# Kernel tuning notes

Hardware: AMD Instinct MI355X
Metric: run time of the kernel (lower is better)

The kernel has to match this reference:

```python
"""Two layers of a bidirectional hybrid encoder trunk with parallel head groups.

Each layer: adaLN-modulated input -> ONE combined projection whose columns are split into
[q | k | v] for 8 two-dimensional neighbourhood-attention heads and [u] for 4 multi-scale
centred pooling channel groups; the two head-group outputs are concatenated and passed through
ONE output projection, gated, and merged into the stream with a DeepNorm post-LayerNorm.
Then an adaLN-modulated squared-ReLU MLP with a DeepNorm post-LayerNorm.

Inputs:  x (BATCH, SEQ, D_MODEL) float32, c (BATCH, D_MODEL) float32, plus per-layer weights
         stacked on a leading DEPTH axis.
Output:  (BATCH, SEQ, D_MODEL)
"""
import jax, jax.numpy as jnp
from jax import lax
import numpy as np

D_MODEL = 1024
BATCH = 16
SEQ = 4096
DEPTH = 2

GRID_W = 64
ATTN_WIDTH = D_MODEL // 2
POOL_WIDTH = D_MODEL - ATTN_WIDTH
HEAD_DIM = 64
N_HEADS = ATTN_WIDTH // HEAD_DIM
WIN_H_MAX = 8
WIN_W = 16
POOL_WINDOWS = (2, 4, 8, 16)
N_POOL_GROUPS = len(POOL_WINDOWS)
POOL_GROUP = POOL_WIDTH // N_POOL_GROUPS
PROJ_WIDTH = 3 * ATTN_WIDTH + POOL_WIDTH
D_FF = 4 * D_MODEL
N_MOD = 6
DN_ALPHA = (2.0 * DEPTH) ** 0.25
DN_BETA = (8.0 * DEPTH) ** -0.25
LN_EPS = 1e-5


def layer_norm(x, g, b):
    xf = x.astype(jnp.float32)
    mu = jnp.mean(xf, axis=-1, keepdims=True)
    var = jnp.mean(jnp.square(xf - mu), axis=-1, keepdims=True)
    y = (xf - mu) * lax.rsqrt(var + LN_EPS)
    return (y * g.astype(jnp.float32) + b.astype(jnp.float32)).astype(x.dtype)


def neighborhood_attention(q, k, v, rpb):
    """q, k, v: (B, S, H, dh); rpb: (H, 2*WIN_H_MAX-1, 2*WIN_W-1). Returns (B, S, H*dh)."""
    b, s, h, dh = q.shape
    rows = s // GRID_W
    kh = min(WIN_H_MAX, rows)
    qg = q.reshape(b, rows, GRID_W, h, dh).transpose(1, 0, 3, 2, 4)
    kg = k.reshape(b, rows, GRID_W, h, dh).transpose(0, 3, 1, 2, 4)
    vg = v.reshape(b, rows, GRID_W, h, dh).transpose(0, 3, 1, 2, 4)
    col = np.arange(GRID_W)
    col_start = np.clip(col - WIN_W // 2, 0, GRID_W - WIN_W)
    col_idx = col_start[:, None] + np.arange(WIN_W)[None, :]
    col_rel = col_idx - col[:, None] + (WIN_W - 1)
    rpb_c = rpb[:, :, col_rel]
    scale = HEAD_DIM ** -0.5

    def row_block(args):
        r, q_r = args
        start = jnp.clip(r - kh // 2, 0, rows - kh)
        key_rows = start + jnp.arange(kh)
        k_win = jnp.take(jnp.take(kg, key_rows, axis=2), col_idx, axis=3)
        v_win = jnp.take(jnp.take(vg, key_rows, axis=2), col_idx, axis=3)
        bias = jnp.take(rpb_c, key_rows - r + (WIN_H_MAX - 1), axis=1)
        bias = bias.transpose(0, 2, 1, 3).astype(jnp.float32)
        sc = jnp.einsum('bhqd,bhrqcd->bhqrc', q_r * scale, k_win).astype(jnp.float32) + bias[None]
        p = jax.nn.softmax(sc.reshape(b, h, GRID_W, kh * WIN_W), axis=-1)
        p = p.reshape(b, h, GRID_W, kh, WIN_W).astype(v_win.dtype)
        return jnp.einsum('bhqrc,bhrqcd->bhqd', p, v_win)

    out = lax.map(row_block, (jnp.arange(rows), qg))
    return out.transpose(1, 0, 3, 2, 4).reshape(b, s, h * dh)


def multiscale_pool(u, w_pool, pool_scale):
    """u: (B, S, POOL_WIDTH). Group g: centred mean over POOL_WINDOWS[g] positions minus token,
    then per-group linear map and per-channel scale."""
    b, s, _ = u.shape
    uf = u.reshape(b, s, N_POOL_GROUPS, POOL_GROUP).astype(jnp.float32)
    csum = jnp.concatenate([jnp.zeros((b, 1, N_POOL_GROUPS, POOL_GROUP), jnp.float32),
                            jnp.cumsum(uf, axis=1)], axis=1)
    t = np.arange(s)[:, None]
    w = np.array(POOL_WINDOWS)[None, :]
    lo = np.clip(t - w // 2, 0, s)
    hi = np.clip(t - w // 2 + w, 0, s)
    g = np.arange(N_POOL_GROUPS)[None, :]
    window_sum = csum[:, hi, g] - csum[:, lo, g]
    count = (hi - lo).astype(np.float32)[None, :, :, None]
    mixed = (window_sum / count - uf).astype(u.dtype)
    y = jnp.einsum('bsgc,gcd->bsgd', mixed, w_pool).reshape(b, s, POOL_WIDTH)
    return y * pool_scale


def setup_inputs(seed: int = 0) -> dict:
    key = jax.random.key(seed)
    ks = jax.random.split(key, 20)
    f32 = jnp.float32
    x = jax.random.normal(ks[0], (BATCH, SEQ, D_MODEL), f32)
    c = jax.random.normal(ks[1], (BATCH, D_MODEL), f32)
    ln_in_g = 1.0 + 0.02 * jax.random.normal(ks[2], (D_MODEL,), f32)
    ln_in_b = 0.02 * jax.random.normal(ks[3], (D_MODEL,), f32)
    w_ada = 0.1 * D_MODEL ** -0.5 * jax.random.normal(ks[4], (DEPTH, D_MODEL, N_MOD * D_MODEL), f32)
    b_ada = 0.01 * jax.random.normal(ks[5], (DEPTH, N_MOD * D_MODEL), f32)
    col_scale = np.concatenate([np.ones(2 * ATTN_WIDTH, np.float32),
                                np.full(ATTN_WIDTH, DN_BETA, np.float32),
                                np.ones(POOL_WIDTH, np.float32)])
    w_in = D_MODEL ** -0.5 * jax.random.normal(ks[6], (DEPTH, D_MODEL, PROJ_WIDTH), f32) * col_scale
    rpb = 0.1 * jax.random.normal(ks[7], (DEPTH, N_HEADS, 2 * WIN_H_MAX - 1, 2 * WIN_W - 1), f32)
    w_pool = POOL_GROUP ** -0.5 * jax.random.normal(ks[8], (DEPTH, N_POOL_GROUPS, POOL_GROUP, POOL_GROUP), f32)
    pool_scale = 1.0 + 0.1 * jax.random.normal(ks[9], (DEPTH, POOL_WIDTH), f32)
    w_out = DN_BETA * D_MODEL ** -0.5 * jax.random.normal(ks[10], (DEPTH, ATTN_WIDTH + POOL_WIDTH, D_MODEL), f32)
    ln1_g = 1.0 + 0.02 * jax.random.normal(ks[11], (DEPTH, D_MODEL), f32)
    ln1_b = 0.02 * jax.random.normal(ks[12], (DEPTH, D_MODEL), f32)
    w_mlp1 = D_MODEL ** -0.5 * jax.random.normal(ks[13], (DEPTH, D_MODEL, D_FF), f32)
    w_mlp2 = DN_BETA * D_FF ** -0.5 * jax.random.normal(ks[14], (DEPTH, D_FF, D_MODEL), f32)
    ln2_g = 1.0 + 0.02 * jax.random.normal(ks[15], (DEPTH, D_MODEL), f32)
    ln2_b = 0.02 * jax.random.normal(ks[16], (DEPTH, D_MODEL), f32)
    return {"x": x, "c": c, "ln_in_g": ln_in_g, "ln_in_b": ln_in_b, "w_ada": w_ada, "b_ada": b_ada,
            "w_in": w_in, "rpb": rpb, "w_pool": w_pool, "pool_scale": pool_scale, "w_out": w_out,
            "ln1_g": ln1_g, "ln1_b": ln1_b, "w_mlp1": w_mlp1, "w_mlp2": w_mlp2,
            "ln2_g": ln2_g, "ln2_b": ln2_b}


def reference(x, c, ln_in_g, ln_in_b, w_ada, b_ada, w_in, rpb, w_pool, pool_scale, w_out,
              ln1_g, ln1_b, w_mlp1, w_mlp2, ln2_g, ln2_b):
    b, s, _ = x.shape
    x = layer_norm(x, ln_in_g, ln_in_b)
    c_act = jax.nn.silu(c)
    for l in range(DEPTH):
        mod = (c_act @ w_ada[l] + b_ada[l])[:, None, :]
        sh_a, sc_a, g_a, sh_m, sc_m, g_m = jnp.split(mod, N_MOD, axis=-1)

        h = x * (1.0 + sc_a) + sh_a
        proj = h @ w_in[l]
        q, k, v, u = jnp.split(proj, [ATTN_WIDTH, 2 * ATTN_WIDTH, 3 * ATTN_WIDTH], axis=-1)
        q = q.reshape(b, s, N_HEADS, HEAD_DIM)
        k = k.reshape(b, s, N_HEADS, HEAD_DIM)
        v = v.reshape(b, s, N_HEADS, HEAD_DIM)
        y_attn = neighborhood_attention(q, k, v, rpb[l])
        y_pool = multiscale_pool(u, w_pool[l], pool_scale[l])
        y = jnp.concatenate([y_attn, y_pool], axis=-1) @ w_out[l]
        x = layer_norm(DN_ALPHA * x + (1.0 + g_a) * y, ln1_g[l], ln1_b[l])

        h = x * (1.0 + sc_m) + sh_m
        f = jnp.square(jax.nn.relu(h @ w_mlp1[l])) @ w_mlp2[l]
        x = layer_norm(DN_ALPHA * x + (1.0 + g_m) * f, ln2_g[l], ln2_b[l])
    return x
```

## Files before the change

kernel.hip:

```cpp
#include <hip/hip_runtime.h>
#include <hip/hip_cooperative_groups.h>
#include <cstdio>
#include <cstdint>
namespace cg = cooperative_groups;

#define LAS __attribute__((address_space(3)))
typedef unsigned short bf16_t;
typedef short bf16x8 __attribute__((ext_vector_type(8)));
typedef float f32x4 __attribute__((ext_vector_type(4)));
typedef float f32x2 __attribute__((ext_vector_type(2)));
typedef unsigned u32x4 __attribute__((ext_vector_type(4)));
typedef unsigned u32x2 __attribute__((ext_vector_type(2)));

#ifndef PROBE_ATT
#define PROBE_ATT 0
#endif
#ifndef PROBE_P0
#define PROBE_P0 0
#endif
#ifndef PROBE_SYNC
#define PROBE_SYNC 0
#endif
#ifndef MK_MULTI
#define MK_MULTI 0
#endif

constexpr int BATCH = 16, SEQ = 4096, D = 1024, DEPTH = 2, M = BATCH * SEQ;
constexpr int PROJ = 2048, FF = 4096, NMOD = 6 * D, AW = 512;
constexpr int NHEAD = 8;
constexpr float LN_EPS = 1e-5f;
constexpr float DN_ALPHA = 1.41421356237309515f;
constexpr float LOG2E = 1.44269504088896341f;
constexpr float QSCALE = 0.125f * LOG2E;
constexpr int RPB_H = 15, RPB_W = 31, RPB_N = RPB_H * RPB_W;

constexpr size_t MiB = (size_t)1 << 20;
constexpr size_t WS_WIN = 0 * MiB;
constexpr size_t WS_WOUT = 8 * MiB;
constexpr size_t WS_W1 = 12 * MiB;
constexpr size_t WS_W2 = 28 * MiB;
constexpr size_t WS_MOD = 44 * MiB;
constexpr size_t WS_CTL = 46 * MiB;
constexpr size_t WS_X = 48 * MiB;
constexpr size_t WS_H = 304 * MiB;
constexpr size_t WS_F = 432 * MiB;
constexpr size_t WS_Q = 432 * MiB;
constexpr size_t WS_K = 496 * MiB;
constexpr size_t WS_VT = 560 * MiB;
constexpr size_t WS_U = 624 * MiB;
constexpr size_t WS_CAT = 688 * MiB;
constexpr size_t WS_END = 944 * MiB;

constexpr int LDS_BYTES = 147456;

namespace pg8 {
constexpr int BM = 256, BK = 64, HALF = 128, HTB = HALF * BK * 2, STAGE_BYTES = 8 * HTB, NXCD = 8, WGM = 8;
__host__ __device__ __forceinline__ int lds_byte(int r, int c) { const int st = (r >> 4) * 2 + (c >> 5), rr = r & 15, cc = c & 31, ob = rr * 64 + cc * 2; return st * 1024 + (ob ^ (((ob >> 9) & 1) << 5)); }
__host__ __device__ __forceinline__ void stage_rc(int b, int& R, int& C) { const int st = b / 1024, sb = b % 1024, swz = sb ^ (((sb >> 9) & 1) << 5); R = (st >> 1) * 16 + swz / 64; C = (st & 1) * 32 + (swz % 64) / 2; }
__host__ __device__ __forceinline__ int perm32(int rho) { const int n = rho >> 4, i = rho & 15; return 8 * (i >> 2) + 4 * n + (i & 3); }

struct Unit { int pm, pn; };
struct Gemm { const bf16_t* A; const bf16_t* Bt; int M, N, K; };

struct StaticOrder {
    int nM, nN, nwg, G, c;
    __device__ void init(int M_, int N_, int G_, int c_) { nM = M_ / BM; nN = N_ / BM; nwg = nM * nN; G = G_; c = c_; }
    __device__ bool next(int i, Unit& u) const {
        const long L = (long)i * G + c; if (L >= nwg) return false;
        int wgid = (int)L; { const int q = nwg / NXCD, r = nwg % NXCD, xcd = wgid % NXCD, off = wgid / NXCD; wgid = (xcd < r ? xcd * (q + 1) : r * (q + 1) + (xcd - r) * q) + off; }
        const int nig = WGM * nN, gid = wgid / nig, fm = gid * WGM, gsz = (nM - fm) < WGM ? (nM - fm) : WGM;
        u.pm = fm + ((wgid % nig) % gsz); u.pn = (wgid % nig) / gsz; return true;
    }
};

__device__ __forceinline__ unsigned cvt_pk_bf16(float lo, float hi) { unsigned r; asm volatile("v_cvt_pk_bf16_f32 %0, %1, %2" : "=v"(r) : "v"(lo), "v"(hi)); return r; }

struct EpiProj {
    static constexpr bool PERM = true, VSWAP = true;
    bf16_t* Q; bf16_t* Kb; bf16_t* Vt; bf16_t* U;
    __device__ __forceinline__ void operator()(const f32x4 (&acc)[2][2][4][2], const Unit& u, int wr, int wc, int fr, int fq) const {
        const int t = u.pn >> 1;
        if (t == 2) {
            const int dg0 = (u.pn & 1) * 256 + wr * 64 + fr; const int b = u.pm >> 4; const int s0 = (u.pm & 15) * 256 + wc * 32 + 8 * fq;
#pragma unroll
            for (int ai = 0; ai < 2; ++ai)
#pragma unroll
                for (int m = 0; m < 4; ++m) { bf16_t* rowp = Vt + (size_t)(b * 512 + dg0 + ai * HALF + m * 16) * SEQ + s0;
#pragma unroll
                    for (int bj = 0; bj < 2; ++bj) { const f32x4 v0 = acc[ai][bj][m][0], v1 = acc[ai][bj][m][1];
                        u32x4 w; w.x = cvt_pk_bf16(v0[0], v0[1]); w.y = cvt_pk_bf16(v0[2], v0[3]); w.z = cvt_pk_bf16(v1[0], v1[1]); w.w = cvt_pk_bf16(v1[2], v1[3]);
                        *(u32x4*)(rowp + bj * HALF) = w; } }
        } else {
            bf16_t* base = Q + (size_t)t * ((size_t)M * AW); const float sc = t == 0 ? QSCALE : 1.0f;
            const int row0 = u.pm * BM + wr * 64 + fr, col0 = (u.pn & 1) * 256 + wc * 32 + 8 * fq;
#pragma unroll
            for (int ai = 0; ai < 2; ++ai)
#pragma unroll
                for (int m = 0; m < 4; ++m) { bf16_t* rowp = base + (size_t)(row0 + ai * HALF + m * 16) * AW + col0;
#pragma unroll
                    for (int bj = 0; bj < 2; ++bj) { const f32x4 v0 = acc[ai][bj][m][0] * sc, v1 = acc[ai][bj][m][1] * sc;
                        u32x4 w; w.x = cvt_pk_bf16(v0[0], v0[1]); w.y = cvt_pk_bf16(v0[2], v0[3]); w.z = cvt_pk_bf16(v1[0], v1[1]); w.w = cvt_pk_bf16(v1[2], v1[3]);
                        *(u32x4*)(rowp + bj * HALF) = w; } }
        }
    }
};
struct EpiRelu2 {
    static constexpr bool PERM = true, VSWAP = false;
    bf16_t* O; int ldc;
    __device__ __forceinline__ void operator()(const f32x4 (&acc)[2][2][4][2], const Unit& u, int wr, int wc, int fr, int fq) const {
        const int row0 = u.pm * BM + wr * 64 + fr, col0 = u.pn * BM + wc * 32 + 8 * fq;
#pragma unroll
        for (int ai = 0; ai < 2; ++ai)
#pragma unroll
            for (int m = 0; m < 4; ++m) { bf16_t* rowp = O + (size_t)(row0 + ai * HALF + m * 16) * ldc + col0;
#pragma unroll
                for (int bj = 0; bj < 2; ++bj) { f32x4 v0 = acc[ai][bj][m][0], v1 = acc[ai][bj][m][1];
#pragma unroll
                    for (int j = 0; j < 4; ++j) { const float a = fmaxf(v0[j], 0.f), b = fmaxf(v1[j], 0.f); v0[j] = a * a; v1[j] = b * b; }
                    u32x4 w; w.x = cvt_pk_bf16(v0[0], v0[1]); w.y = cvt_pk_bf16(v0[2], v0[3]); w.z = cvt_pk_bf16(v1[0], v1[1]); w.w = cvt_pk_bf16(v1[2], v1[3]);
                    *(u32x4*)(rowp + bj * HALF) = w; } }
    }
};
struct EpiRes {
    static constexpr bool PERM = true, VSWAP = false;
    bf16_t* H; const float* mod; int sh_off, sc_off, g_off;
    __device__ __forceinline__ void operator()(const f32x4 (&acc)[2][2][4][2], const Unit& u, int wr, int wc, int fr, int fq) const {
        const int row0 = u.pm * BM + wr * 64 + fr, col0 = u.pn * BM + wc * 32 + 8 * fq; const int b = u.pm >> 4;
        const float* mb = mod + (size_t)b * NMOD + col0;
        f32x4 shv[2][2], aiv[2][2], g1v[2][2];
#pragma unroll
        for (int bj = 0; bj < 2; ++bj)
#pragma unroll
            for (int n = 0; n < 2; ++n) { shv[bj][n] = *(const f32x4*)(mb + sh_off + bj * HALF + 4 * n); const f32x4 s1 = *(const f32x4*)(mb + sc_off + bj * HALF + 4 * n) + 1.0f;
                aiv[bj][n] = (f32x4){DN_ALPHA / s1.x, DN_ALPHA / s1.y, DN_ALPHA / s1.z, DN_ALPHA / s1.w}; g1v[bj][n] = *(const f32x4*)(mb + g_off + bj * HALF + 4 * n) + 1.0f; }
#pragma unroll
        for (int ai = 0; ai < 2; ++ai)
#pragma unroll
            for (int m = 0; m < 4; ++m) { bf16_t* rowp = H + (size_t)(row0 + ai * HALF + m * 16) * D + col0;
#pragma unroll
                for (int bj = 0; bj < 2; ++bj) { const u32x4 hw = *(const u32x4*)(rowp + bj * HALF);
                    f32x4 h0, h1; h0.x = __builtin_bit_cast(float, hw.x << 16); h0.y = __builtin_bit_cast(float, hw.x & 0xffff0000u); h0.z = __builtin_bit_cast(float, hw.y << 16); h0.w = __builtin_bit_cast(float, hw.y & 0xffff0000u);
                    h1.x = __builtin_bit_cast(float, hw.z << 16); h1.y = __builtin_bit_cast(float, hw.z & 0xffff0000u); h1.z = __builtin_bit_cast(float, hw.w << 16); h1.w = __builtin_bit_cast(float, hw.w & 0xffff0000u);
                    const f32x4 z0 = (h0 - shv[bj][0]) * aiv[bj][0] + g1v[bj][0] * acc[ai][bj][m][0], z1 = (h1 - shv[bj][1]) * aiv[bj][1] + g1v[bj][1] * acc[ai][bj][m][1];
                    u32x4 w; w.x = cvt_pk_bf16(z0[0], z0[1]); w.y = cvt_pk_bf16(z0[2], z0[3]); w.z = cvt_pk_bf16(z1[0], z1[1]); w.w = cvt_pk_bf16(z1[2], z1[3]);
                    *(u32x4*)(rowp + bj * HALF) = w; }
                asm volatile("" ::: "memory"); }
    }
};

template <class Epi, bool ALIGN_EPI>
__device__ __forceinline__ void gemm_phase(LAS unsigned char* lds, const Gemm g, const StaticOrder& S, const Epi& E) {
    int tid = threadIdx.x; asm volatile("" : "+v"(tid));
    const int wid = __builtin_amdgcn_readfirstlane(tid >> 6), lane = tid & 63, wr = wid >> 2, wc = wid & 3, fr = lane & 15, fq = lane >> 4;
    const int K = g.K, nt = K / BK;
    unsigned voffA[2], voffB[2];
#pragma unroll
    for (int i = 0; i < 2; ++i) { int R, C; stage_rc(tid * 16 + i * 8192, R, C); const int Rb = Epi::PERM ? ((R & ~31) + perm32(R & 31)) : R;
        voffA[i] = (unsigned)(R * K + C) * 2u; voffB[i] = (unsigned)(Rb * K + C) * 2u; }
    const size_t kstep = (size_t)(BK * 2);
    const size_t hstep = (size_t)HALF * K * 2;
    const size_t tstep = 2 * hstep;
    const unsigned ldsw = (unsigned)wid * 1024u;
    const int aoff = lds_byte(wr * 64 + fr, fq * 8), boff = lds_byte(wc * 32 + fr, fq * 8);
#define PG8_SA(b, h) (((b) * 2 + (h)) * HTB)
#define PG8_SB(b, h) ((4 + (b) * 2 + (h)) * HTB)
#define PG8_STAGE(bufoff, gbase, voff) do { _Pragma("unroll") for (int _i = 0; _i < 2; ++_i) \
        __builtin_amdgcn_global_load_lds((const unsigned*)((const char*)(gbase) + (voff)[_i]), (LAS unsigned*)(lds + (bufoff) + ldsw + _i * 8192), 16, 0, 0); } while (0)
#define PG8_LDA(dst, b, h) do { _Pragma("unroll") for (int m = 0; m < 4; ++m) _Pragma("unroll") for (int k = 0; k < 2; ++k) dst[m][k] = *(const LAS bf16x8*)(lds + PG8_SA(b, h) + aoff + m * 2048 + k * 1024); } while (0)
#define PG8_LDB(dst, b, h) do { _Pragma("unroll") for (int n = 0; n < 2; ++n) _Pragma("unroll") for (int k = 0; k < 2; ++k) dst[n][k] = *(const LAS bf16x8*)(lds + PG8_SB(b, h) + boff + n * 2048 + k * 1024); } while (0)
#define PG8_MMA(ai, bj, At, Bt) do { __builtin_amdgcn_s_setprio(1); _Pragma("unroll") for (int m = 0; m < 4; ++m) _Pragma("unroll") for (int n = 0; n < 2; ++n) _Pragma("unroll") for (int k = 0; k < 2; ++k) \
        acc[ai][bj][m][n] = __builtin_amdgcn_mfma_f32_16x16x32_bf16(Bt[n][k], At[m][k], acc[ai][bj][m][n], 0, 0, 0); __builtin_amdgcn_s_setprio(0); } while (0)
#define PG8_WAIT_V(n) asm volatile("s_waitcnt vmcnt(" #n ")" ::: "memory")
#define PG8_WAIT_L(n) asm volatile("s_waitcnt lgkmcnt(" #n ")" ::: "memory")
#define PG8_BAR __builtin_amdgcn_s_barrier()
#define PG8_SCHED __builtin_amdgcn_sched_barrier(0)
#define PG8_PTRS(u, pa, pb) do { const bool _sw = Epi::VSWAP && (((u).pn >> 1) == 2); const char* _a = (const char*)g.A + (size_t)(u).pm * tstep; const char* _b = (const char*)g.Bt + (size_t)(u).pn * tstep; pa = _sw ? _b : _a; pb = _sw ? _a : _b; } while (0)
    Unit cur, nxt; int ui = 0;
    if (!S.next(0, cur)) return;
    f32x4 acc[2][2][4][2];
#pragma unroll
    for (int a = 0; a < 2; ++a)
#pragma unroll
        for (int b = 0; b < 2; ++b)
#pragma unroll
            for (int m = 0; m < 4; ++m)
// ... 201 lines not shown
            if (r < I_1) { transpose_item(a.w_mlp1 + (size_t)l * D * FF, FF, (bf16_t*)(ws + WS_W1) + (size_t)l * FF * D, D, scr, r / 128, r % 128, lane); continue; } r -= I_1;
            transpose_item(a.w_mlp2 + (size_t)l * FF * D, D, (bf16_t*)(ws + WS_W2) + (size_t)l * D * FF, FF, scr, r / 32, r % 32, lane);
        }
    }
}

template <bool SRC_BF16, bool OUT_F32>
__device__ __forceinline__ void ln_phase(const void* srcv, float* dstF, bf16_t* dstH, const float* g, const float* bt, const float* sc, const float* sh, int G, int bid, int tid) {
    asm volatile("" : "+v"(tid));
    const int lane = tid & 63, wave = tid >> 6;
    const int gw = bid * 8 + wave, NGW = G * 8;
    const int rpw = (M + NGW - 1) / NGW;
    const int r0 = gw * rpw, r1 = (r0 + rpw < M) ? r0 + rpw : M;
    if (r0 >= M) return;
    const int c0 = 8 * lane;
    f32x4 gv[4], bv[4], scv[4], shv[4];
#pragma unroll
    for (int j = 0; j < 4; ++j) { const int cj = c0 + (j >> 1) * 512 + (j & 1) * 4; gv[j] = *(const f32x4*)(g + cj); bv[j] = *(const f32x4*)(bt + cj); scv[j] = (f32x4){1.f, 1.f, 1.f, 1.f}; shv[j] = (f32x4){0.f, 0.f, 0.f, 0.f}; }
    int curb = -1;
    f32x4 v[4]; f32x4 nf[4]; u32x4 nb[2];
    if (SRC_BF16) { const bf16_t* p = (const bf16_t*)srcv + (size_t)r0 * D + c0; nb[0] = *(const u32x4*)p; nb[1] = *(const u32x4*)(p + 512); }
    else { const float* p = (const float*)srcv + (size_t)r0 * D + c0; nf[0] = *(const f32x4*)p; nf[1] = *(const f32x4*)(p + 4); nf[2] = *(const f32x4*)(p + 512); nf[3] = *(const f32x4*)(p + 516); }
    for (int r = r0; r < r1; ++r) {
        if (SRC_BF16) {
#pragma unroll
            for (int q = 0; q < 2; ++q) { v[2 * q].x = bflo(nb[q].x); v[2 * q].y = bfhi(nb[q].x); v[2 * q].z = bflo(nb[q].y); v[2 * q].w = bfhi(nb[q].y); v[2 * q + 1].x = bflo(nb[q].z); v[2 * q + 1].y = bfhi(nb[q].z); v[2 * q + 1].z = bflo(nb[q].w); v[2 * q + 1].w = bfhi(nb[q].w); }
        } else {
#pragma unroll
            for (int j = 0; j < 4; ++j) v[j] = nf[j];
        }
        if (r + 1 < r1) {
            if (SRC_BF16) { const bf16_t* p = (const bf16_t*)srcv + (size_t)(r + 1) * D + c0; nb[0] = *(const u32x4*)p; nb[1] = *(const u32x4*)(p + 512); }
            else { const float* p = (const float*)srcv + (size_t)(r + 1) * D + c0; nf[0] = *(const f32x4*)p; nf[1] = *(const f32x4*)(p + 4); nf[2] = *(const f32x4*)(p + 512); nf[3] = *(const f32x4*)(p + 516); }
        }
        const int b = r >> 12;
        if (!OUT_F32 && b != curb) { curb = b;
#pragma unroll
            for (int j = 0; j < 4; ++j) { const int cj = c0 + (j >> 1) * 512 + (j & 1) * 4; scv[j] = *(const f32x4*)(sc + (size_t)b * NMOD + cj) + 1.0f; shv[j] = *(const f32x4*)(sh + (size_t)b * NMOD + cj); } }
        float s = 0.f;
#pragma unroll
        for (int j = 0; j < 4; ++j) s += (v[j].x + v[j].y) + (v[j].z + v[j].w);
        const float mean = wave_sum(s) * (1.f / D); float s2 = 0.f;
#pragma unroll
        for (int j = 0; j < 4; ++j) { v[j] = v[j] - mean; s2 += (v[j].x * v[j].x + v[j].y * v[j].y) + (v[j].z * v[j].z + v[j].w * v[j].w); }
        const float rstd = 1.f / sqrtf(wave_sum(s2) * (1.f / D) + LN_EPS);
#pragma unroll
        for (int j = 0; j < 4; ++j) v[j] = v[j] * rstd * gv[j] + bv[j];
        if (OUT_F32) { float* p = dstF + (size_t)r * D + c0; *(f32x4*)p = v[0]; *(f32x4*)(p + 4) = v[1]; *(f32x4*)(p + 512) = v[2]; *(f32x4*)(p + 516) = v[3]; }
        else {
#pragma unroll
            for (int j = 0; j < 4; ++j) v[j] = v[j] * scv[j] + shv[j];
            bf16_t* p = dstH + (size_t)r * D + c0;
            u32x4 w0, w1; w0.x = pk2(v[0].x, v[0].y); w0.y = pk2(v[0].z, v[0].w); w0.z = pk2(v[1].x, v[1].y); w0.w = pk2(v[1].z, v[1].w);
            w1.x = pk2(v[2].x, v[2].y); w1.y = pk2(v[2].z, v[2].w); w1.z = pk2(v[3].x, v[3].y); w1.w = pk2(v[3].z, v[3].w);
            *(u32x4*)p = w0; *(u32x4*)(p + 512) = w1;
        }
    }
}

__device__ __forceinline__ void add8(float (&s)[8], const u32x4 w) { s[0] += bflo(w.x); s[1] += bfhi(w.x); s[2] += bflo(w.y); s[3] += bfhi(w.y); s[4] += bflo(w.z); s[5] += bfhi(w.z); s[6] += bflo(w.w); s[7] += bfhi(w.w); }
__device__ __forceinline__ void sub8(float (&s)[8], const u32x4 w) { s[0] -= bflo(w.x); s[1] -= bfhi(w.x); s[2] -= bflo(w.y); s[3] -= bfhi(w.y); s[4] -= bflo(w.z); s[5] -= bfhi(w.z); s[6] -= bflo(w.w); s[7] -= bfhi(w.w); }
template <int W>
__device__ __forceinline__ void pool_lane(const bf16_t* Ubc  , bf16_t* catc  , int T0) {
    constexpr int HW = W / 2, NL = 8 + W - 1;
    u32x4 raw[NL];
#pragma unroll
    for (int k = 0; k < NL; ++k) { const int tk = T0 - HW + k; const int tc = tk < 0 ? 0 : (tk > SEQ - 1 ? SEQ - 1 : tk); u32x4 v = *(const u32x4*)(Ubc + (size_t)tc * AW);
        if (tk != tc) v = (u32x4){0u, 0u, 0u, 0u}; raw[k] = v; }
    float sm[8];
#pragma unroll
    for (int e = 0; e < 8; ++e) sm[e] = 0.f;
#pragma unroll
    for (int k = 0; k < W; ++k) add8(sm, raw[k]);
#pragma unroll
    for (int o = 0; o < 8; ++o) {
        int lo = T0 + o - HW, hi = lo + W; lo = lo < 0 ? 0 : lo; hi = hi > SEQ ? SEQ : hi; const float ic = 1.0f / (float)(hi - lo);
        const u32x4 c = raw[o + HW];
        u32x4 w; w.x = pk2(sm[0] * ic - bflo(c.x), sm[1] * ic - bfhi(c.x)); w.y = pk2(sm[2] * ic - bflo(c.y), sm[3] * ic - bfhi(c.y));
        w.z = pk2(sm[4] * ic - bflo(c.z), sm[5] * ic - bfhi(c.z)); w.w = pk2(sm[6] * ic - bflo(c.w), sm[7] * ic - bfhi(c.w));
        *(u32x4*)(catc + (size_t)(T0 + o) * D) = w;
        if (o < 7) { add8(sm, raw[o + W]); sub8(sm, raw[o]); }
    }
}
__device__ __forceinline__ void attn_pool_phase(LAS unsigned char* lds, const bf16_t* Qb, const bf16_t* Kb, const bf16_t* Vt, const bf16_t* Ub, bf16_t* cat, const float* rpb_l, int G, int bid, int tid) {
    asm volatile("" : "+v"(tid));
    LAS float* tab = (LAS float*)lds;
    for (int i = tid; i < NHEAD * RPB_N; i += 512) tab[i] = rpb_l[i] * LOG2E;
    __syncthreads();
    const int lane = tid & 63, h = __builtin_amdgcn_readfirstlane(tid >> 6), q16 = lane & 15, g4 = lane >> 4;
    const LAS float* tabh = tab + h * RPB_N;
    const bool xl = (G == 256); const int nun = xl ? 4 : (BATCH * 64 + G - 1) / G;
    for (int k = 0; k < nun; ++k) {
        const int unit = xl ? ((bid & 7) * 128 + k * 32 + (bid >> 3)) : (bid + k * G);
        if (unit >= BATCH * 64) break;
        const int b = unit >> 6, r = unit & 63; const int rs = r < 4 ? 0 : (r > 60 ? 56 : r - 4);
        const size_t tok0 = (size_t)b * SEQ + r * 64;
#pragma unroll 1
        for (int j = 0; j < 4; ++j) {
            const int cb = (j == 0) ? 0 : (j == 1) ? 8 : (j == 2) ? 24 : 32;
            const int qc = 16 * j + q16; const int cs = qc < 8 ? 0 : (qc > 56 ? 48 : qc - 8);
            const bf16_t* qp = Qb + (tok0 + qc) * AW + h * 64 + g4 * 8;
            const bf16x8 q0 = *(const bf16x8*)qp, q1 = *(const bf16x8*)(qp + 32);
            bf16x8 kf[8][2][2];
            const bf16_t* kbase = Kb + ((size_t)b * SEQ + rs * 64 + cb + (q16 >> 2) * 8 + (q16 & 3)) * AW + h * 64 + g4 * 8;
#pragma unroll
            for (int i = 0; i < 8; ++i)
#pragma unroll
                for (int hh = 0; hh < 2; ++hh) { const bf16_t* kp = kbase + (size_t)(i * 64 + hh * 4) * AW; kf[i][hh][0] = *(const bf16x8*)kp; kf[i][hh][1] = *(const bf16x8*)(kp + 32); }
            __builtin_amdgcn_sched_barrier(0);
            f32x4 s[8][2];
            float mx = -1e30f;
#pragma unroll
            for (int i = 0; i < 8; ++i)
#pragma unroll
                for (int hh = 0; hh < 2; ++hh) {
                    f32x4 acc = (f32x4){0.f, 0.f, 0.f, 0.f};
                    acc = __builtin_amdgcn_mfma_f32_16x16x32_bf16(kf[i][hh][0], q0, acc, 0, 0, 0);
                    acc = __builtin_amdgcn_mfma_f32_16x16x32_bf16(kf[i][hh][1], q1, acc, 0, 0, 0);
                    const LAS float* trow = tabh + (rs + i - r + 7) * RPB_W;
#pragma unroll
                    for (int jj = 0; jj < 4; ++jj) {
                        const int kc = cb + g4 * 8 + hh * 4 + jj; const bool valid = (kc >= cs) && (kc < cs + 16);
                        int bi = kc - qc + 15; bi = bi < 0 ? 0 : (bi > 30 ? 30 : bi);
                        const float sv = valid ? acc[jj] + trow[bi] : -1e30f;
                        acc[jj] = sv; mx = fmaxf(mx, sv);
                    }
                    s[i][hh] = acc;
                }
            bf16x8 vf[8][4];
            const bf16_t* vbase = Vt + ((size_t)(b * 512 + h * 64 + q16)) * SEQ + rs * 64 + cb + g4 * 8;
#pragma unroll
            for (int i = 0; i < 8; ++i)
#pragma unroll
                for (int db = 0; db < 4; ++db) vf[i][db] = *(const bf16x8*)(vbase + (size_t)(db * 16) * SEQ + i * 64);
            __builtin_amdgcn_sched_barrier(0);
            mx = fmaxf(mx, __shfl_xor(mx, 16)); mx = fmaxf(mx, __shfl_xor(mx, 32));
            float sum = 0.f;
            u32x4 pw[8];
#pragma unroll
            for (int i = 0; i < 8; ++i) {
#pragma unroll
                for (int hh = 0; hh < 2; ++hh)
#pragma unroll
                    for (int jj = 0; jj < 4; ++jj) { const float p = __builtin_amdgcn_exp2f(s[i][hh][jj] - mx); s[i][hh][jj] = p; sum += p; }
                pw[i].x = pg8::cvt_pk_bf16(s[i][0][0], s[i][0][1]); pw[i].y = pg8::cvt_pk_bf16(s[i][0][2], s[i][0][3]); pw[i].z = pg8::cvt_pk_bf16(s[i][1][0], s[i][1][1]); pw[i].w = pg8::cvt_pk_bf16(s[i][1][2], s[i][1][3]);
            }
            sum += __shfl_xor(sum, 16); sum += __shfl_xor(sum, 32);
            f32x4 o[4];
#pragma unroll
            for (int db = 0; db < 4; ++db) o[db] = (f32x4){0.f, 0.f, 0.f, 0.f};
#pragma unroll
            for (int i = 0; i < 8; ++i) {
                const bf16x8 pf = __builtin_bit_cast(bf16x8, pw[i]);
#pragma unroll
                for (int db = 0; db < 4; ++db) o[db] = __builtin_amdgcn_mfma_f32_16x16x32_bf16(vf[i][db], pf, o[db], 0, 0, 0);
            }
            const float inv = 1.0f / sum;
            bf16_t* op = cat + (tok0 + qc) * D + h * 64 + g4 * 4;
#pragma unroll
            for (int db = 0; db < 4; ++db) { u32x2 w; w.x = pg8::cvt_pk_bf16(o[db][0] * inv, o[db][1] * inv); w.y = pg8::cvt_pk_bf16(o[db][2] * inv, o[db][3] * inv); *(u32x2*)(op + db * 16) = w; }
        }
        {
            const int gidx = h & 3, hfl = h >> 2; const int T0 = r * 64 + hfl * 32 + g4 * 8; const int chan = gidx * 128 + q16 * 8;
            const bf16_t* Ubc = Ub + (size_t)b * SEQ * AW + chan; bf16_t* catc = cat + (size_t)b * SEQ * D + 512 + chan;
            if (gidx == 0) pool_lane<2>(Ubc, catc, T0); else if (gidx == 1) pool_lane<4>(Ubc, catc, T0); else if (gidx == 2) pool_lane<8>(Ubc, catc, T0); else pool_lane<16>(Ubc, catc, T0);
        }
    }
}

constexpr int N_PHASES = 2 + 7 * DEPTH;
__global__ void __launch_bounds__(512, 2) fwd_megakernel(Args a) {
    extern __shared__ __attribute__((aligned(16))) unsigned char lds_raw[];
    LAS unsigned char* lds = (LAS unsigned char*)lds_raw;
    cg::grid_group grid = cg::this_grid();
    const int tid = threadIdx.x, bid = blockIdx.x, G = gridDim.x;
    unsigned char* ws = a.ws;
    bf16_t* H = (bf16_t*)(ws + WS_H); bf16_t* F = (bf16_t*)(ws + WS_F);
    bf16_t* Qb = (bf16_t*)(ws + WS_Q); bf16_t* Kb = (bf16_t*)(ws + WS_K); bf16_t* Vt = (bf16_t*)(ws + WS_VT); bf16_t* Ub = (bf16_t*)(ws + WS_U); bf16_t* CAT = (bf16_t*)(ws + WS_CAT);
    const float* mod = (const float*)(ws + WS_MOD);
    const int lo = a.ph_lo, hi = a.ph_hi;
#define IN(k) (lo <= (k) && (k) < hi)
    unsigned* barw = (unsigned*)(ws + WS_CTL);
    volatile LAS unsigned* misc = (volatile LAS unsigned*)(lds + 131072 + 1024);
    if (bid == 0) { for (int i = tid; i < XCD_BAR_WORDS; i += 512) barw[i] = 0u; }
    if (tid < 2) misc[tid] = 0u;
    __syncthreads();
    XcdBarrier xbar; xbar.bar = barw; xbar.x = 0; xbar.st = misc;
#define SEAM(k) do { if (IN(k) && IN((k) + 1)) { if ((k) == 0) { grid.sync(); xbar = xcd_barrier_post(barw, misc); } else xcd_barrier(xbar); } } while (0)

    if (IN(0)) { for (int rep = 0; rep <= PROBE_P0; ++rep) { p0_prologue(a, lds, G, bid, tid); if (rep < PROBE_P0) __syncthreads(); } }
    SEAM(0);
    if (IN(1)) { ln_phase<false, false>(a.x, nullptr, H, a.ln_in_g, a.ln_in_b, mod + 1 * D, mod + 0 * D, G, bid, tid); }
    SEAM(1);
#pragma unroll 1
    for (int l = 0; l < DEPTH; ++l) {
        const int p = 2 + 7 * l;
        const float* modl = mod + (size_t)l * BATCH * NMOD;
        if (IN(p + 0)) {
            pg8::Gemm g{H, (const bf16_t*)(ws + WS_WIN) + (size_t)l * PROJ * D, M, PROJ, D}; pg8::StaticOrder S; S.init(M, PROJ, G, bid);
            pg8::EpiProj E{Qb, Kb, Vt, Ub};
            pg8::gemm_phase<pg8::EpiProj, true>(lds, g, S, E);
        }
        SEAM(p + 0);
        if (IN(p + 1)) { for (int rep = 0; rep <= PROBE_ATT; ++rep) { attn_pool_phase(lds, Qb, Kb, Vt, Ub, CAT, a.rpb + (size_t)l * NHEAD * RPB_N, G, bid, tid); if (rep < PROBE_ATT) xcd_barrier(xbar); } }
        SEAM(p + 1);
        if (IN(p + 2)) {
            pg8::Gemm g{CAT, (const bf16_t*)(ws + WS_WOUT) + (size_t)l * D * D, M, D, D}; pg8::StaticOrder S; S.init(M, D, G, bid);
            pg8::EpiRes E{H, modl, 0 * D, 1 * D, 2 * D};
            pg8::gemm_phase<pg8::EpiRes, true>(lds, g, S, E);
        }
        SEAM(p + 2);
        if (IN(p + 3)) { ln_phase<true, false>(H, nullptr, H, a.ln1_g + l * D, a.ln1_b + l * D, modl + 4 * D, modl + 3 * D, G, bid, tid); }
        SEAM(p + 3);
        if (IN(p + 4)) {
            pg8::Gemm g{H, (const bf16_t*)(ws + WS_W1) + (size_t)l * FF * D, M, FF, D}; pg8::StaticOrder S; S.init(M, FF, G, bid);
            pg8::EpiRelu2 E{F, FF};
            pg8::gemm_phase<pg8::EpiRelu2, true>(lds, g, S, E);
        }
        SEAM(p + 4);
        if (IN(p + 5)) {
            pg8::Gemm g{F, (const bf16_t*)(ws + WS_W2) + (size_t)l * D * FF, M, D, FF}; pg8::StaticOrder S; S.init(M, D, G, bid);
            pg8::EpiRes E{H, modl, 3 * D, 4 * D, 5 * D};
            pg8::gemm_phase<pg8::EpiRes, true>(lds, g, S, E);
        }
        SEAM(p + 5);
        if (IN(p + 6)) {
            const bool lastl = (l == DEPTH - 1);
            const float* modn = mod + (size_t)(lastl ? l : l + 1) * BATCH * NMOD;
            if (lastl) ln_phase<true, true>(H, a.out, nullptr, a.ln2_g + l * D, a.ln2_b + l * D, modn, modn, G, bid, tid);
            else ln_phase<true, false>(H, nullptr, H, a.ln2_g + l * D, a.ln2_b + l * D, modn + 1 * D, modn + 0 * D, G, bid, tid);
        }
        SEAM(p + 6);
    }
    for (int rep = 0; rep < PROBE_SYNC; ++rep) xcd_barrier(xbar);
#undef IN
#undef SEAM
}

extern "C" void kernel_launch(void* const* d_in, const int* in_sizes, int n_in, void* d_out, int out_size, void* d_ws, size_t ws_size, hipStream_t stream) {
    static int grid = 0;
    if (grid == 0) {
        if (n_in != 17 || in_sizes[0] != M * D || out_size != M * D || ws_size < WS_END) { fprintf(stderr, "kernel_launch: unexpected shapes / workspace (n_in %d, in0 %d, out %d, ws %zu)\n", n_in, n_in > 0 ? in_sizes[0] : -1, out_size, ws_size); grid = -1; return; }
        int dev = 0, cus = 0, per_cu = 0;
        hipGetDevice(&dev); hipDeviceGetAttribute(&cus, hipDeviceAttributeMultiprocessorCount, dev);
        if (hipFuncSetAttribute((const void*)fwd_megakernel, hipFuncAttributeMaxDynamicSharedMemorySize, LDS_BYTES) != hipSuccess) { fprintf(stderr, "kernel_launch: hipFuncSetAttribute failed\n"); grid = -1; return; }
        if (hipOccupancyMaxActiveBlocksPerMultiprocessor(&per_cu, (const void*)fwd_megakernel, 512, LDS_BYTES) != hipSuccess || per_cu < 1) { per_cu = 1; (void)hipGetLastError(); }
        grid = (cus > 0 ? cus : 256) * per_cu;
    }
    if (grid < 0) return;
    Args a{};
    a.x = (const float*)d_in[0]; a.c = (const float*)d_in[1]; a.ln_in_g = (const float*)d_in[2]; a.ln_in_b = (const float*)d_in[3]; a.w_ada = (const float*)d_in[4]; a.b_ada = (const float*)d_in[5];
    a.w_in = (const float*)d_in[6]; a.rpb = (const float*)d_in[7]; a.w_pool = (const float*)d_in[8]; a.pool_scale = (const float*)d_in[9]; a.w_out = (const float*)d_in[10];
    a.ln1_g = (const float*)d_in[11]; a.ln1_b = (const float*)d_in[12]; a.w_mlp1 = (const float*)d_in[13]; a.w_mlp2 = (const float*)d_in[14]; a.ln2_g = (const float*)d_in[15]; a.ln2_b = (const float*)d_in[16];
    a.out = (float*)d_out; a.ws = (unsigned char*)d_ws;
#if MK_MULTI
    for (int p = 0; p < N_PHASES; ++p) { a.ph_lo = p; a.ph_hi = p + 1; hipLaunchKernelGGL(fwd_megakernel, dim3(grid), dim3(512), LDS_BYTES, stream, a); }
#else
    a.ph_lo = 0; a.ph_hi = N_PHASES;
    void* args[] = {&a};
    hipError_t e = hipLaunchCooperativeKernel((const void*)fwd_megakernel, dim3(grid), dim3(512), args, LDS_BYTES, stream);
    if (e != hipSuccess) fprintf(stderr, "kernel_launch: cooperative launch failed: %s (grid %d)\n", hipGetErrorString(e), grid);
#endif
}
```

Baseline: 3.858 ms.

## Use column-major chunked Q/K/V layout, padded RPB table, and XCD-aware virtual block ids

The projection epilogue now writes Q and K as per-(batch, head, 8-channel group) token-major chunks, and V as 8-token by 64-channel tiles. The neighbourhood attention loads then read contiguous 16-byte vectors instead of rows strided by 512 elements. The relative-position-bias table is padded to 64 columns with zeros, which removes the per-element clamp and index arithmetic. A virtual block id derived from per-XCD arrival counters replaces the hardware block id for GEMM and attention scheduling, to improve locality per XCD. This adds more barrier bookkeeping and strided epilogue stores, and it relies on the new layouts staying consistent across phases.

```diff
diff --git a/kernel.hip b/kernel.hip
--- a/kernel.hip
+++ b/kernel.hip
@@ -17,6 +17,9 @@
 #endif
 #ifndef PROBE_P0
 #define PROBE_P0 0
+#endif
+#ifndef PROBE_MODE
+#define PROBE_MODE 0
 #endif
 #ifndef PROBE_SYNC
 #define PROBE_SYNC 0
@@ -85,22 +88,26 @@
 #pragma unroll
             for (int ai = 0; ai < 2; ++ai)
 #pragma unroll
-                for (int m = 0; m < 4; ++m) { bf16_t* rowp = Vt + (size_t)(b * 512 + dg0 + ai * HALF + m * 16) * SEQ + s0;
+                for (int m = 0; m < 4; ++m) { const int dg = dg0 + ai * HALF + m * 16;
+                    bf16_t* rowp = Vt + ((size_t)(b * 8 + (dg >> 6)) * (SEQ / 8) + (s0 >> 3)) * 512 + (dg & 63) * 8;
 #pragma unroll
                     for (int bj = 0; bj < 2; ++bj) { const f32x4 v0 = acc[ai][bj][m][0], v1 = acc[ai][bj][m][1];
                         u32x4 w; w.x = cvt_pk_bf16(v0[0], v0[1]); w.y = cvt_pk_bf16(v0[2], v0[3]); w.z = cvt_pk_bf16(v1[0], v1[1]); w.w = cvt_pk_bf16(v1[2], v1[3]);
-                        *(u32x4*)(rowp + bj * HALF) = w; } }
+                        *(u32x4*)(rowp + (size_t)bj * (HALF / 8) * 512) = w; } }
         } else {
             bf16_t* base = Q + (size_t)t * ((size_t)M * AW); const float sc = t == 0 ? QSCALE : 1.0f;
             const int row0 = u.pm * BM + wr * 64 + fr, col0 = (u.pn & 1) * 256 + wc * 32 + 8 * fq;
+            const bool cm = t < 2; const int bq = u.pm >> 4;
 #pragma unroll
             for (int ai = 0; ai < 2; ++ai)
 #pragma unroll
-                for (int m = 0; m < 4; ++m) { bf16_t* rowp = base + (size_t)(row0 + ai * HALF + m * 16) * AW + col0;
+                for (int m = 0; m < 4; ++m) { const int row = row0 + ai * HALF + m * 16;
+                    bf16_t* rowp = cm ? base + ((size_t)(bq * 64 + (col0 >> 3)) * SEQ + (row & (SEQ - 1))) * 8 : base + (size_t)row * AW + col0;
+                    const size_t bjs = cm ? (size_t)(HALF / 8) * SEQ * 8 : (size_t)HALF;
 #pragma unroll
                     for (int bj = 0; bj < 2; ++bj) { const f32x4 v0 = acc[ai][bj][m][0] * sc, v1 = acc[ai][bj][m][1] * sc;
                         u32x4 w; w.x = cvt_pk_bf16(v0[0], v0[1]); w.y = cvt_pk_bf16(v0[2], v0[3]); w.z = cvt_pk_bf16(v1[0], v1[1]); w.w = cvt_pk_bf16(v1[2], v1[3]);
-                        *(u32x4*)(rowp + bj * HALF) = w; } }
+                        *(u32x4*)(rowp + bj * bjs) = w; } }
         }
     }
 };
@@ -468,13 +475,13 @@
         if (o < 7) { add8(sm, raw[o + W]); sub8(sm, raw[o]); }
     }
 }
-__device__ __forceinline__ void attn_pool_phase(LAS unsigned char* lds, const bf16_t* Qb, const bf16_t* Kb, const bf16_t* Vt, const bf16_t* Ub, bf16_t* cat, const float* rpb_l, int G, int bid, int tid) {
+__device__ __forceinline__ void attn_pool_phase(LAS unsigned char* lds, const bf16_t* Qb, const bf16_t* Kb, const bf16_t* Vt, const bf16_t* Ub, bf16_t* cat, const float* rpb_l, int G, int bid, int tid, int mode = 0) {
     asm volatile("" : "+v"(tid));
     LAS float* tab = (LAS float*)lds;
-    for (int i = tid; i < NHEAD * RPB_N; i += 512) tab[i] = rpb_l[i] * LOG2E;
+    for (int i = tid; i < NHEAD * RPB_H * 64; i += 512) { const int c = (i & 63) - 16, hr = i >> 6; tab[i] = (c >= 0 && c < RPB_W) ? rpb_l[hr * RPB_W + c] * LOG2E : 0.f; }
     __syncthreads();
     const int lane = tid & 63, h = __builtin_amdgcn_readfirstlane(tid >> 6), q16 = lane & 15, g4 = lane >> 4;
-    const LAS float* tabh = tab + h * RPB_N;
+    const LAS float* tabh = tab + h * (RPB_H * 64) + 16;
     const bool xl = (G == 256); const int nun = xl ? 4 : (BATCH * 64 + G - 1) / G;
     for (int k = 0; k < nun; ++k) {
         const int unit = xl ? ((bid & 7) * 128 + k * 32 + (bid >> 3)) : (bid + k * G);
@@ -482,17 +489,20 @@
         const int b = unit >> 6, r = unit & 63; const int rs = r < 4 ? 0 : (r > 60 ? 56 : r - 4);
         const size_t tok0 = (size_t)b * SEQ + r * 64;
 #pragma unroll 1
-        for (int j = 0; j < 4; ++j) {
+        for (int j = 0; j < ((mode & 2) ? 0 : 4); ++j) {
             const int cb = (j == 0) ? 0 : (j == 1) ? 8 : (j == 2) ? 24 : 32;
             const int qc = 16 * j + q16; const int cs = qc < 8 ? 0 : (qc > 56 ? 48 : qc - 8);
-            const bf16_t* qp = Qb + (tok0 + qc) * AW + h * 64 + g4 * 8;
-            const bf16x8 q0 = *(const bf16x8*)qp, q1 = *(const bf16x8*)(qp + 32);
+            const int tb0 = cb + g4 * 8 - qc + 15;
+            const int vlo = cs - (cb + g4 * 8);
+            const size_t cbase = ((size_t)(b * 8 + h) * 8 + g4) * SEQ;
+            const bf16_t* qp = Qb + (cbase + r * 64 + qc) * 8;
+            const bf16x8 q0 = *(const bf16x8*)qp, q1 = *(const bf16x8*)(qp + (size_t)4 * SEQ * 8);
             bf16x8 kf[8][2][2];
-            const bf16_t* kbase = Kb + ((size_t)b * SEQ + rs * 64 + cb + (q16 >> 2) * 8 + (q16 & 3)) * AW + h * 64 + g4 * 8;
+            const bf16_t* kbase = Kb + (cbase + rs * 64 + cb + (q16 >> 2) * 8 + (q16 & 3)) * 8;
 #pragma unroll
             for (int i = 0; i < 8; ++i)
 #pragma unroll
-                for (int hh = 0; hh < 2; ++hh) { const bf16_t* kp = kbase + (size_t)(i * 64 + hh * 4) * AW; kf[i][hh][0] = *(const bf16x8*)kp; kf[i][hh][1] = *(const bf16x8*)(kp + 32); }
+                for (int hh = 0; hh < 2; ++hh) { const bf16_t* kp = kbase + (size_t)(i * 64 + hh * 4) * 8; kf[i][hh][0] = *(const bf16x8*)kp; kf[i][hh][1] = *(const bf16x8*)(kp + (size_t)4 * SEQ * 8); }
             __builtin_amdgcn_sched_barrier(0);
             f32x4 s[8][2];
             float mx = -1e30f;
@@ -503,22 +513,22 @@
                     f32x4 acc = (f32x4){0.f, 0.f, 0.f, 0.f};
                     acc = __builtin_amdgcn_mfma_f32_16x16x32_bf16(kf[i][hh][0], q0, acc, 0, 0, 0);
                     acc = __builtin_amdgcn_mfma_f32_16x16x32_bf16(kf[i][hh][1], q1, acc, 0, 0, 0);
-                    const LAS float* trow = tabh + (rs + i - r + 7) * RPB_W;
+                    const LAS float* trow = tabh + (rs + i - r + 7) * 64 + tb0 + hh * 4;
 #pragma unroll
                     for (int jj = 0; jj < 4; ++jj) {
-                        const int kc = cb + g4 * 8 + hh * 4 + jj; const bool valid = (kc >= cs) && (kc < cs + 16);
-                        int bi = kc - qc + 15; bi = bi < 0 ? 0 : (bi > 30 ? 30 : bi);
-                        const float sv = valid ? acc[jj] + trow[bi] : -1e30f;
+                        const float bv = trow[jj];
+                        const bool valid = (unsigned)(hh * 4 + jj - vlo) < 16u;
+                        const float sv = valid ? acc[jj] + bv : -1e30f;
                         acc[jj] = sv; mx = fmaxf(mx, sv);
                     }
                     s[i][hh] = acc;
                 }
             bf16x8 vf[8][4];
-            const bf16_t* vbase = Vt + ((size_t)(b * 512 + h * 64 + q16)) * SEQ + rs * 64 + cb + g4 * 8;
+            const bf16_t* vbase = Vt + (((size_t)(b * 8 + h) * (SEQ / 8) + (rs * 64 + cb) / 8 + g4) * 64 + q16) * 8;
 #pragma unroll
             for (int i = 0; i < 8; ++i)
 #pragma unroll
-                for (int db = 0; db < 4; ++db) vf[i][db] = *(const bf16x8*)(vbase + (size_t)(db * 16) * SEQ + i * 64);
+                for (int db = 0; db < 4; ++db) vf[i][db] = *(const bf16x8*)(vbase + (size_t)i * 8 * 512 + db * 128);
             __builtin_amdgcn_sched_barrier(0);
             mx = fmaxf(mx, __shfl_xor(mx, 16)); mx = fmaxf(mx, __shfl_xor(mx, 32));
             float sum = 0.f;
@@ -546,7 +556,7 @@
 #pragma unroll
             for (int db = 0; db < 4; ++db) { u32x2 w; w.x = pg8::cvt_pk_bf16(o[db][0] * inv, o[db][1] * inv); w.y = pg8::cvt_pk_bf16(o[db][2] * inv, o[db][3] * inv); *(u32x2*)(op + db * 16) = w; }
         }
-        {
+        if (!(mode & 1)) {
             const int gidx = h & 3, hfl = h >> 2; const int T0 = r * 64 + hfl * 32 + g4 * 8; const int chan = gidx * 128 + q16 * 8;
             const bf16_t* Ubc = Ub + (size_t)b * SEQ * AW + chan; bf16_t* catc = cat + (size_t)b * SEQ * D + 512 + chan;
             if (gidx == 0) pool_lane<2>(Ubc, catc, T0); else if (gidx == 1) pool_lane<4>(Ubc, catc, T0); else if (gidx == 2) pool_lane<8>(Ubc, catc, T0); else pool_lane<16>(Ubc, catc, T0);
@@ -568,11 +578,15 @@
 #define IN(k) (lo <= (k) && (k) < hi)
     unsigned* barw = (unsigned*)(ws + WS_CTL);
     volatile LAS unsigned* misc = (volatile LAS unsigned*)(lds + 131072 + 1024);
-    if (bid == 0) { for (int i = tid; i < XCD_BAR_WORDS; i += 512) barw[i] = 0u; }
-    if (tid < 2) misc[tid] = 0u;
+    if (bid == 0) { for (int i = tid; i < 4608; i += 512) barw[i] = 0u; }
+    if (tid < 8) misc[tid] = 0u;
     __syncthreads();
     XcdBarrier xbar; xbar.bar = barw; xbar.x = 0; xbar.st = misc;
-#define SEAM(k) do { if (IN(k) && IN((k) + 1)) { if ((k) == 0) { grid.sync(); xbar = xcd_barrier_post(barw, misc); } else xcd_barrier(xbar); } } while (0)
+    int vb = bid;
+#define SEAM(k) do { if (IN(k) && IN((k) + 1)) { if ((k) == 0) { grid.sync(); xbar = xcd_barrier_post(barw, misc); if (tid == 0) misc[2] = xb_add(&barw[3456 + 64 * xbar.x], 1u); } \
+        else { xcd_barrier(xbar); if ((k) == 1) { \
+            if (tid == 0) { bool ok = (G % 8 == 0) && xbar.x < 8u; for (int j = 0; j < 8; ++j) ok = ok && (xb_ld(&barw[3456 + 64 * j]) == (unsigned)(G / 8)); misc[3] = ok ? 1u : 0u; } \
+            __syncthreads(); if (misc[3]) vb = (int)(misc[2] * 8u + xbar.x); } } } } while (0)
 
     if (IN(0)) { for (int rep = 0; rep <= PROBE_P0; ++rep) { p0_prologue(a, lds, G, bid, tid); if (rep < PROBE_P0) __syncthreads(); } }
     SEAM(0);
@@ -583,15 +597,15 @@
         const int p = 2 + 7 * l;
         const float* modl = mod + (size_t)l * BATCH * NMOD;
         if (IN(p + 0)) {
-            pg8::Gemm g{H, (const bf16_t*)(ws + WS_WIN) + (size_t)l * PROJ * D, M, PROJ, D}; pg8::StaticOrder S; S.init(M, PROJ, G, bid);
+            pg8::Gemm g{H, (const bf16_t*)(ws + WS_WIN) + (size_t)l * PROJ * D, M, PROJ, D}; pg8::StaticOrder S; S.init(M, PROJ, G, vb);
             pg8::EpiProj E{Qb, Kb, Vt, Ub};
             pg8::gemm_phase<pg8::EpiProj, true>(lds, g, S, E);
         }
         SEAM(p + 0);
-        if (IN(p + 1)) { for (int rep = 0; rep <= PROBE_ATT; ++rep) { attn_pool_phase(lds, Qb, Kb, Vt, Ub, CAT, a.rpb + (size_t)l * NHEAD * RPB_N, G, bid, tid); if (rep < PROBE_ATT) xcd_barrier(xbar); } }
+        if (IN(p + 1)) { for (int rep = 0; rep <= PROBE_ATT; ++rep) { attn_pool_phase(lds, Qb, Kb, Vt, Ub, CAT, a.rpb + (size_t)l * NHEAD * RPB_N, G, vb, tid, rep == 0 ? 0 : PROBE_MODE); if (rep < PROBE_ATT) xcd_barrier(xbar); } }
         SEAM(p + 1);
         if (IN(p + 2)) {
-            pg8::Gemm g{CAT, (const bf16_t*)(ws + WS_WOUT) + (size_t)l * D * D, M, D, D}; pg8::StaticOrder S; S.init(M, D, G, bid);
+            pg8::Gemm g{CAT, (const bf16_t*)(ws + WS_WOUT) + (size_t)l * D * D, M, D, D}; pg8::StaticOrder S; S.init(M, D, G, vb);
             pg8::EpiRes E{H, modl, 0 * D, 1 * D, 2 * D};
             pg8::gemm_phase<pg8::EpiRes, true>(lds, g, S, E);
         }
@@ -599,13 +613,13 @@
         if (IN(p + 3)) { ln_phase<true, false>(H, nullptr, H, a.ln1_g + l * D, a.ln1_b + l * D, modl + 4 * D, modl + 3 * D, G, bid, tid); }
         SEAM(p + 3);
         if (IN(p + 4)) {
-            pg8::Gemm g{H, (const bf16_t*)(ws + WS_W1) + (size_t)l * FF * D, M, FF, D}; pg8::StaticOrder S; S.init(M, FF, G, bid);
+            pg8::Gemm g{H, (const bf16_t*)(ws + WS_W1) + (size_t)l * FF * D, M, FF, D}; pg8::StaticOrder S; S.init(M, FF, G, vb);
             pg8::EpiRelu2 E{F, FF};
             pg8::gemm_phase<pg8::EpiRelu2, true>(lds, g, S, E);
         }
         SEAM(p + 4);
         if (IN(p + 5)) {
-            pg8::Gemm g{F, (const bf16_t*)(ws + WS_W2) + (size_t)l * D * FF, M, D, FF}; pg8::StaticOrder S; S.init(M, D, G, bid);
+            pg8::Gemm g{F, (const bf16_t*)(ws + WS_W2) + (size_t)l * D * FF, M, D, FF}; pg8::StaticOrder S; S.init(M, D, G, vb);
             pg8::EpiRes E{H, modl, 3 * D, 4 * D, 5 * D};
             pg8::gemm_phase<pg8::EpiRes, true>(lds, g, S, E);
         }
```

After: 3.597 ms. -6.8%, faster.
